# Kernel optimization log

Hardware: AMD Instinct MI355X
Metric: run time of the kernel (lower is better)

The kernel has to match this reference:

```python
import math, functools
import jax, jax.numpy as jnp
from jax import lax

D_MODEL = 1024
BATCH = 16
SEQ = 2048
DEPTH = 2
DEC_BATCH = 16
DEC_SEQ = 16
PAST_LEN = 2048

CHUNK = 64
HEAD_DIM = 64
N_MIXERS = 2
A_HEADS = 16
A_LEFT_CHUNKS = 8
A_REL_CLIP = 128
B_Q_HEADS = 16
B_KV_HEADS = 4
B_WINDOW = 128
B_LEFT_CHUNKS = B_WINDOW // CHUNK
D_FF = 2816
ROPE_THETA = 10000.0
LN_EPS = 1e-5
DEEPNORM_ALPHA = (2.0 * DEPTH) ** 0.25
DEEPNORM_BETA = (8.0 * DEPTH) ** -0.25
N_A_LAYERS = (DEPTH + 1) // 2
N_B_LAYERS = DEPTH // 2


def _layer_norm(x, g, b):
    xf = x.astype(jnp.float32)
    mu = jnp.mean(xf, axis=-1, keepdims=True)
    var = jnp.mean(jnp.square(xf - mu), axis=-1, keepdims=True)
    y = (xf - mu) * lax.rsqrt(var + LN_EPS) * g.astype(jnp.float32) + b.astype(jnp.float32)
    return y.astype(x.dtype)


def _post_norm(x, sub, g, b):
    return _layer_norm(DEEPNORM_ALPHA * x + sub, g, b)


def _swiglu(x, w_in, w_down):
    gate, up = jnp.split(x @ w_in, 2, axis=-1)
    return (jax.nn.silu(gate) * up) @ w_down


def _rope(x, pos):
    half = HEAD_DIM // 2
    inv = ROPE_THETA ** (-jnp.arange(half, dtype=jnp.float32) / half)
    ang = pos.astype(jnp.float32)[:, None] * inv[None, :]
    cos = jnp.cos(ang)[None, :, None, :]
    sin = jnp.sin(ang)[None, :, None, :]
    xf = x.astype(jnp.float32)
    x1, x2 = xf[..., :half], xf[..., half:]
    return jnp.concatenate([x1 * cos - x2 * sin, x2 * cos + x1 * sin], axis=-1).astype(x.dtype)


def _split_qkv(h, hq, hkv):
    bsz, t, _ = h.shape
    q, k, v = jnp.split(h, [hq * HEAD_DIM, (hq + hkv) * HEAD_DIM], axis=-1)
    return (q.reshape(bsz, t, hq, HEAD_DIM), k.reshape(bsz, t, hkv, HEAD_DIM),
            v.reshape(bsz, t, hkv, HEAD_DIM))


def _rel_bias(table, q_off, k_off):
    rel = jnp.clip(q_off[:, None] - k_off[None, :], -A_REL_CLIP, A_REL_CLIP) + A_REL_CLIP
    return table.astype(jnp.float32)[:, rel][:, None]


def _attend(q, k, v, valid, bias, sinks):
    s = jnp.einsum("bqhgd,bkhd->bhgqk", q, k, preferred_element_type=jnp.float32) * (HEAD_DIM ** -0.5)
    if bias is not None:
        s = s + bias
    if valid is not None:
        s = jnp.where(valid, s, -jnp.inf)
    if sinks is None:
        p = jax.nn.softmax(s, axis=-1)
    else:
        sk = sinks.astype(jnp.float32)[None, :, :, None, None]
        m = jnp.maximum(jnp.max(s, axis=-1, keepdims=True), sk)
        e = jnp.exp(s - m)
        p = e / (jnp.sum(e, axis=-1, keepdims=True) + jnp.exp(sk - m))
    return jnp.einsum("bhgqk,bkhd->bqhgd", p.astype(v.dtype), v)


def _band_attention(q, k, v, n_left, bias, sinks):
    bsz, s_len, hkv, g, hd = q.shape
    n_chunks = s_len // CHUNK
    pad = n_left * CHUNK
    band = pad + CHUNK
    kp = jnp.pad(k, ((0, 0), (pad, 0), (0, 0), (0, 0)))
    vp = jnp.pad(v, ((0, 0), (pad, 0), (0, 0), (0, 0)))
    qc = jnp.moveaxis(q.reshape(bsz, n_chunks, CHUNK, hkv, g, hd), 1, 0)
    offs = jnp.arange(band) - pad

    def one_chunk(args):
        c, qb = args
        start = c * CHUNK
        kb = lax.dynamic_slice_in_dim(kp, start, band, axis=1)
        vb = lax.dynamic_slice_in_dim(vp, start, band, axis=1)
        valid = (start + offs >= 0)[None, :]
        return _attend(qb, kb, vb, valid, bias, sinks)

    out = lax.map(one_chunk, (jnp.arange(n_chunks), qc))
    return jnp.moveaxis(out, 0, 1).reshape(bsz, s_len, hkv * g * hd)


def _mixer_a_prompt(x, w_qkv, w_o, table):
    bsz, s_len, _ = x.shape
    q, k, v = _split_qkv(x @ w_qkv, A_HEADS, A_HEADS)
    pad = A_LEFT_CHUNKS * CHUNK
    bias = _rel_bias(table, jnp.arange(CHUNK), jnp.arange(pad + CHUNK) - pad)
    o = _band_attention(q.reshape(bsz, s_len, A_HEADS, 1, HEAD_DIM), k, v, A_LEFT_CHUNKS, bias, None)
    keep = min(pad, s_len)
    return o @ w_o, k[:, s_len - keep:], v[:, s_len - keep:]


def _mixer_a_step(x, w_qkv, w_o, table, k_cache, v_cache):
    bsz, t, _ = x.shape
    q, k, v = _split_qkv(x @ w_qkv, A_HEADS, A_HEADS)
    lc = k_cache.shape[1]
    kk = jnp.concatenate([k_cache, k], axis=1)
    vv = jnp.concatenate([v_cache, v], axis=1)
    bias = _rel_bias(table, jnp.arange(t), jnp.arange(lc + t) - lc)
    o = _attend(q.reshape(bsz, t, A_HEADS, 1, HEAD_DIM), kk, vv, None, bias, None)
    return o.reshape(bsz, t, A_HEADS * HEAD_DIM) @ w_o, k, v


def _mixer_b_prompt(x, w_qkv, w_o, sinks):
    bsz, s_len, _ = x.shape
    q, k, v = _split_qkv(x @ w_qkv, B_Q_HEADS, B_KV_HEADS)
    pos = jnp.arange(s_len)
    q, k = _rope(q, pos), _rope(k, pos)
    g = B_Q_HEADS // B_KV_HEADS
    o = _band_attention(q.reshape(bsz, s_len, B_KV_HEADS, g, HEAD_DIM), k, v, B_LEFT_CHUNKS,
                        None, sinks.reshape(B_KV_HEADS, g))
    keep = min(B_WINDOW, s_len)
    return o @ w_o, k[:, s_len - keep:], v[:, s_len - keep:]


def _mixer_b_step(x, w_qkv, w_o, sinks, k_cache, v_cache):
    bsz, t, _ = x.shape
    q, k, v = _split_qkv(x @ w_qkv, B_Q_HEADS, B_KV_HEADS)
    pos = PAST_LEN + jnp.arange(t)
    q, k = _rope(q, pos), _rope(k, pos)
    g = B_Q_HEADS // B_KV_HEADS
    kk = jnp.concatenate([k_cache, k], axis=1)
    vv = jnp.concatenate([v_cache, v], axis=1)
    o = _attend(q.reshape(bsz, t, B_KV_HEADS, g, HEAD_DIM), kk, vv, None, None,
                sinks.reshape(B_KV_HEADS, g))
    return o.reshape(bsz, t, B_Q_HEADS * HEAD_DIM) @ w_o, k, v


def _macaron_layer(x, i, mixer, ln_g, ln_b, w_ffn_in, w_ffn_down):
    x = _post_norm(x, 0.5 * _swiglu(x, w_ffn_in[i, 0], w_ffn_down[i, 0]), ln_g[i, 0], ln_b[i, 0])
    m, k_new, v_new = mixer(x)
    x = _post_norm(x, m, ln_g[i, 1], ln_b[i, 1])
    x = _post_norm(x, 0.5 * _swiglu(x, w_ffn_in[i, 1], w_ffn_down[i, 1]), ln_g[i, 2], ln_b[i, 2])
    return x, k_new, v_new


def setup_inputs(seed: int = 0) -> dict:
    key = jax.random.key(seed)
    ks = jax.random.split(key, 16)
    f32 = jnp.float32

    def nrm(k, shape, scale):
        return scale * jax.random.normal(k, shape, f32)

    la = min(A_LEFT_CHUNKS * CHUNK, PAST_LEN)
    lb = min(B_WINDOW, PAST_LEN)
    qkv_b_cols = (B_Q_HEADS + 2 * B_KV_HEADS) * HEAD_DIM
    return {
        "x_prompt": nrm(ks[0], (BATCH, SEQ, D_MODEL), 1.0),
        "x_sample": nrm(ks[1], (DEC_BATCH, DEC_SEQ, D_MODEL), 1.0),
        "cache_a_k": nrm(ks[2], (N_A_LAYERS, DEC_BATCH, la, A_HEADS, HEAD_DIM), 1.0),
        "cache_a_v": nrm(ks[3], (N_A_LAYERS, DEC_BATCH, la, A_HEADS, HEAD_DIM), 1.0),
        "cache_b_k": nrm(ks[4], (N_B_LAYERS, DEC_BATCH, lb, B_KV_HEADS, HEAD_DIM), 1.0),
        "cache_b_v": nrm(ks[5], (N_B_LAYERS, DEC_BATCH, lb, B_KV_HEADS, HEAD_DIM), 1.0),
        "ln_g": 1.0 + nrm(ks[6], (DEPTH, 3, D_MODEL), 0.02),
        "ln_b": nrm(ks[7], (DEPTH, 3, D_MODEL), 0.02),
        "w_ffn_in": nrm(ks[8], (DEPTH, 2, D_MODEL, 2 * D_FF), D_MODEL ** -0.5),
        "w_ffn_down": nrm(ks[9], (DEPTH, 2, D_FF, D_MODEL), DEEPNORM_BETA * D_FF ** -0.5),
        "w_qkv_a": nrm(ks[10], (N_A_LAYERS, D_MODEL, 3 * A_HEADS * HEAD_DIM), D_MODEL ** -0.5),
        "w_o_a": nrm(ks[11], (N_A_LAYERS, A_HEADS * HEAD_DIM, D_MODEL),
                     DEEPNORM_BETA * (A_HEADS * HEAD_DIM) ** -0.5),
        "rel_bias_a": nrm(ks[12], (N_A_LAYERS, A_HEADS, 2 * A_REL_CLIP + 1), 0.5),
        "w_qkv_b": nrm(ks[13], (N_B_LAYERS, D_MODEL, qkv_b_cols), D_MODEL ** -0.5),
        "w_o_b": nrm(ks[14], (N_B_LAYERS, B_Q_HEADS * HEAD_DIM, D_MODEL),
                     DEEPNORM_BETA * (B_Q_HEADS * HEAD_DIM) ** -0.5),
        "sinks_b": nrm(ks[15], (N_B_LAYERS, B_Q_HEADS), 1.0),
    }


def reference(x_prompt, x_sample, cache_a_k, cache_a_v, cache_b_k, cache_b_v,
              ln_g, ln_b, w_ffn_in, w_ffn_down, w_qkv_a, w_o_a, rel_bias_a,
              w_qkv_b, w_o_b, sinks_b):
    xp, xs = x_prompt, x_sample
    ak_p, av_p, bk_p, bv_p = [], [], [], []
    ak_s, av_s, bk_s, bv_s = [], [], [], []
    for i in range(DEPTH):
        j = i // N_MIXERS
        if i % N_MIXERS == 0:
            mix_p = functools.partial(_mixer_a_prompt, w_qkv=w_qkv_a[j], w_o=w_o_a[j], table=rel_bias_a[j])
            mix_s = functools.partial(_mixer_a_step, w_qkv=w_qkv_a[j], w_o=w_o_a[j], table=rel_bias_a[j],
                                      k_cache=cache_a_k[j], v_cache=cache_a_v[j])
        else:
            mix_p = functools.partial(_mixer_b_prompt, w_qkv=w_qkv_b[j], w_o=w_o_b[j], sinks=sinks_b[j])
            mix_s = functools.partial(_mixer_b_step, w_qkv=w_qkv_b[j], w_o=w_o_b[j], sinks=sinks_b[j],
                                      k_cache=cache_b_k[j], v_cache=cache_b_v[j])
        xp, kp_new, vp_new = _macaron_layer(xp, i, mix_p, ln_g, ln_b, w_ffn_in, w_ffn_down)
        xs, ks_new, vs_new = _macaron_layer(xs, i, mix_s, ln_g, ln_b, w_ffn_in, w_ffn_down)
        if i % N_MIXERS == 0:
            ak_p.append(kp_new); av_p.append(vp_new); ak_s.append(ks_new); av_s.append(vs_new)
        else:
            bk_p.append(kp_new); bv_p.append(vp_new); bk_s.append(ks_new); bv_s.append(vs_new)
    return (xp, xs,
            jnp.stack(ak_p), jnp.stack(av_p), jnp.stack(bk_p), jnp.stack(bv_p),
            jnp.stack(ak_s), jnp.stack(av_s), jnp.stack(bk_s), jnp.stack(bv_s))
```

## Files before the change

### kernel.hip

```cpp
#include <hip/hip_runtime.h>
#include <hip/hip_cooperative_groups.h>
#include <cstdio>
#include <cstdint>
namespace cg = cooperative_groups;
namespace pg8 {
#define PG8_LAS __attribute__((address_space(3)))
typedef unsigned short bf16_t;
typedef short bf16x8 __attribute__((ext_vector_type(8)));
typedef float f32x4 __attribute__((ext_vector_type(4)));
typedef unsigned u32x4 __attribute__((ext_vector_type(4)));
constexpr int BM = 256, BK = 64, HALF = 128, HTB = HALF * BK * 2  , STAGE_BYTES = 8 * HTB, NXCD = 8, WGM = 8;

__host__ __device__ __forceinline__ int lds_byte(int r, int c) { const int st = (r >> 4) * 2 + (c >> 5), rr = r & 15, cc = c & 31, ob = rr * 64 + cc * 2; return st * 1024 + (ob ^ (((ob >> 9) & 1) << 5)); }
__host__ __device__ __forceinline__ void stage_rc(int b, int& R, int& C) { const int st = b / 1024, sb = b % 1024, swz = sb ^ (((sb >> 9) & 1) << 5); R = (st >> 1) * 16 + swz / 64; C = (st & 1) * 32 + (swz % 64) / 2; }
__host__ __device__ __forceinline__ int perm32(int rho) { const int n = rho >> 4, i = rho & 15; return 8 * (i >> 2) + 4 * n + (i & 3); }

struct Unit { int pm, pn; };
struct Gemm { const bf16_t* A; const bf16_t* Bt; int M, N, K; };

struct StaticOrder {
    int nM, nN, nwg, G, c;
    __host__ __device__ void init(int M, int N, int G_, int c_) { nM = M / BM; nN = N / BM; nwg = nM * nN; G = G_; c = c_; }
    __host__ __device__ bool next(int i, Unit& u) const {
        const long L = (long)i * G + c; if (L >= nwg) return false;
// ... 338 lines not shown
                } else {
                    const int kc = hit * 64 + dlo;
                    if (!sample) {
                        *(u32x2*)(cx.Kp + (unsigned)row * 256 + kc) = pk4(lo); *(u32x2*)(cx.Kp + (unsigned)row * 256 + kc + 32) = pk4(hi);
                        if (pos >= 1920) { float* o = okp + ((unsigned)(b * 128 + pos - 1920) * 256 + kc); *(f32x4*)o = lo; *(f32x4*)(o + 32) = hi; }
                    } else {
                        bf16_t* kd = cx.Ks + ((unsigned)(b * 160 + 128 + pos) * 256 + kc); *(u32x2*)kd = pk4(lo); *(u32x2*)(kd + 32) = pk4(hi);
                        float* o = oks + ((unsigned)(b * 16 + pos) * 256 + kc); *(f32x4*)o = lo; *(f32x4*)(o + 32) = hi;
                    }
                }
            }
        } else {
#pragma unroll
            for (int bj = 0; bj < 2; ++bj)
#pragma unroll
                for (int n = 0; n < 2; ++n) {
                    const int hc = bj * 128 + wc * 32 + n * 16 + 4 * fq, kvh = hc >> 6, d = hc & 63;
                    const f32x4 v = (va[bj][n] - mean * *(const f32x4*)(cx.c1 + ns0 + bj * 128 + n * 16)) * rstd + *(const f32x4*)(cx.c2 + ns0 + bj * 128 + n * 16);
                    if (!sample) {
                        bf16_t* vt = cx.Vtp + ((unsigned)((b * 4 + kvh) * 64 + d) * 2048 + pos);
#pragma unroll
                        for (int j = 0; j < 4; ++j) vt[(unsigned)j * 2048] = (bf16_t)f2bf(v[j]);
                        if (pos >= 1920) *(f32x4*)(ovp + ((unsigned)(b * 128 + pos - 1920) * 256 + hc)) = v;
                    } else {
                        bf16_t* vt = cx.Vts + ((unsigned)((b * 4 + kvh) * 64 + d) * 160 + 128 + pos);
#pragma unroll
                        for (int j = 0; j < 4; ++j) vt[(unsigned)j * 160] = (bf16_t)f2bf(v[j]);
                        *(f32x4*)(ovs + ((unsigned)(b * 16 + pos) * 256 + hc)) = v;
                    }
                }
        }
    }
    PG8_EPI_WALK()
};

template <class Epi>
__device__ __forceinline__ void small_gemm(PG8_LAS unsigned char* lds, const bf16_t* A, const bf16_t* Bt, int N, int K, const Epi& E) {
    typedef float f32x16 __attribute__((ext_vector_type(16)));
    int tid_o = threadIdx.x; asm volatile("" : "+v"(tid_o));
    const int tid = tid_o, wid = __builtin_amdgcn_readfirstlane(tid >> 6), lane = tid & 63, r = lane & 31, h = lane >> 5;
    const int ntiles = 8 * (N / 64), ks = K / 8;
    PG8_LAS float* part = (PG8_LAS float*)lds;
    const typename Epi::Ctx cx = E.ctx();
    for (int tile = blockIdx.x; tile < ntiles; tile += gridDim.x) {
        const int tm = tile & 7, tn = tile >> 3, pn = tn >> 2, wc = tn & 3;
        const bf16_t* ap = A + (size_t)(MP + tm * 32 + r) * K + wid * ks + 8 * h;
        const bf16_t* bp0 = Bt + (size_t)(pn * 256 + wc * 32 + r) * K + wid * ks + 8 * h;
        const bf16_t* bp1 = bp0 + (size_t)128 * K;
        f32x16 acc0, acc1;
#pragma unroll
        for (int i = 0; i < 16; ++i) { acc0[i] = 0.f; acc1[i] = 0.f; }
#pragma unroll 2
        for (int k0 = 0; k0 < ks; k0 += 16) {
            const bf16x8 a = *(const bf16x8*)(ap + k0), b0 = *(const bf16x8*)(bp0 + k0), b1 = *(const bf16x8*)(bp1 + k0);
            acc0 = __builtin_amdgcn_mfma_f32_32x32x16_bf16(b0, a, acc0, 0, 0, 0);
            acc1 = __builtin_amdgcn_mfma_f32_32x32x16_bf16(b1, a, acc1, 0, 0, 0);
        }
#pragma unroll
        for (int g = 0; g < 4; ++g) {
            *(PG8_LAS f32x4*)(part + ((wid * 2 + 0) * 32 + r) * 36 + 8 * g + 4 * h) = (f32x4){acc0[4 * g], acc0[4 * g + 1], acc0[4 * g + 2], acc0[4 * g + 3]};
            *(PG8_LAS f32x4*)(part + ((wid * 2 + 1) * 32 + r) * 36 + 8 * g + 4 * h) = (f32x4){acc1[4 * g], acc1[4 * g + 1], acc1[4 * g + 2], acc1[4 * g + 3]};
        }
        __syncthreads();
        if (wid < 2) {
            const int fr = lane & 15, fq = lane >> 4, rr = wid * 16 + fr;
            f32x4 v[2][2];
#pragma unroll
            for (int bj = 0; bj < 2; ++bj)
#pragma unroll
                for (int n = 0; n < 2; ++n) {
                    f32x4 s = *(const PG8_LAS f32x4*)(part + ((0 * 2 + bj) * 32 + rr) * 36 + 16 * n + 4 * fq);
#pragma unroll
                    for (int w = 1; w < 8; ++w) s += *(const PG8_LAS f32x4*)(part + ((w * 2 + bj) * 32 + rr) * 36 + 16 * n + 4 * fq);
                    v[bj][n] = s;
                }
            E.row_op(cx, 128, pn, wc, MP + tm * 32 + rr, fq, v);
        }
        __syncthreads();
    }
}
}
template <bool MODE_A>
__device__ __forceinline__ void attn_wave(const bf16_t* Qrow0, int ldq, int nq, const bf16_t* Kb, int ldk, const bf16_t* Vt, int ldv,
                                          int kt0, int kt1, int nvalid, int qpos0, const float* tab, float sink, bf16_t* Orow0, int ldo, int lane) {
    const int r = lane & 31, h = lane >> 5;
    const int qr = r < nq ? r : nq - 1;
    bf16x8 qf[4];
#pragma unroll
    for (int s = 0; s < 4; ++s) qf[s] = *(const bf16x8*)(Qrow0 + (size_t)qr * ldq + 16 * s + 8 * h);
    const int pr = (r & ~12) | ((r & 4) << 1) | ((r & 8) >> 1);
    f32x16 O0, O1;
#pragma unroll
    for (int i = 0; i < 16; ++i) { O0[i] = 0.f; O1[i] = 0.f; }
    float mrun = MODE_A ? -1e30f : sink * LOG2E;
    float l = MODE_A ? 0.f : (h == 0 ? 1.f : 0.f);
    const float SC = 0.125f * LOG2E;
    const float tconst = MODE_A ? tab[256] * LOG2E : 0.f;
    for (int kt = kt0; kt < kt1; ++kt) {
        const int k0 = kt * 32;
        const bf16_t* kp = Kb + (size_t)(k0 + pr) * ldk + 8 * h;
        bf16x8 kf[4], vf[2][2];
#pragma unroll
        for (int s = 0; s < 4; ++s) kf[s] = *(const bf16x8*)(kp + 16 * s);
#pragma unroll
        for (int dt = 0; dt < 2; ++dt)
#pragma unroll
            for (int s = 0; s < 2; ++s) vf[dt][s] = *(const bf16x8*)(Vt + (size_t)(dt * 32 + r) * ldv + k0 + 16 * s + 8 * h);
        f32x16 S;
#pragma unroll
        for (int i = 0; i < 16; ++i) S[i] = 0.f;
#pragma unroll
        for (int s = 0; s < 4; ++s) S = __builtin_amdgcn_mfma_f32_32x32x16_bf16(kf[s], qf[s], S, 0, 0, 0);
        float t[16];
        const int qp = qpos0 + r;
        const bool farblk = MODE_A && (qpos0 - (k0 + 31) >= 128);
        float mx = -1e30f;
#pragma unroll
        for (int i = 0; i < 16; ++i) {
            const int key = k0 + 16 * (i >> 3) + 8 * h + (i & 7);
            float bias = 0.f;
            if (MODE_A) {
                if (farblk) bias = tconst;
                else { int rel = qp - key; rel = rel < -128 ? -128 : (rel > 128 ? 128 : rel); bias = tab[rel + 128] * LOG2E; }
            }
            float v = S[i] * SC + bias;
            if (key >= nvalid) v = -1e30f;
            t[i] = v; mx = fmaxf(mx, v);
        }
        mx = fmaxf(mx, __shfl_xor(mx, 32));
        const float mnew = fmaxf(mrun, mx);
        const float alpha = __builtin_amdgcn_exp2f(mrun - mnew);
        mrun = mnew;
        float ps = 0.f;
#pragma unroll
        for (int i = 0; i < 16; ++i) { t[i] = __builtin_amdgcn_exp2f(t[i] - mnew); ps += t[i]; }
        l = l * alpha + ps;
#pragma unroll
        for (int i = 0; i < 16; ++i) { O0[i] *= alpha; O1[i] *= alpha; }
        bf16x8 pf[2];
#pragma unroll
        for (int s = 0; s < 2; ++s) {
            u32x4 w; w.x = pg8::cvt_pk_bf16(t[8 * s + 0], t[8 * s + 1]); w.y = pg8::cvt_pk_bf16(t[8 * s + 2], t[8 * s + 3]);
            w.z = pg8::cvt_pk_bf16(t[8 * s + 4], t[8 * s + 5]); w.w = pg8::cvt_pk_bf16(t[8 * s + 6], t[8 * s + 7]);
            pf[s] = __builtin_bit_cast(bf16x8, w);
        }
        O0 = __builtin_amdgcn_mfma_f32_32x32x16_bf16(vf[0][0], pf[0], O0, 0, 0, 0);
        O0 = __builtin_amdgcn_mfma_f32_32x32x16_bf16(vf[0][1], pf[1], O0, 0, 0, 0);
        O1 = __builtin_amdgcn_mfma_f32_32x32x16_bf16(vf[1][0], pf[0], O1, 0, 0, 0);
        O1 = __builtin_amdgcn_mfma_f32_32x32x16_bf16(vf[1][1], pf[1], O1, 0, 0, 0);
    }
    l += __shfl_xor(l, 32);
    const float inv = 1.0f / l;
    if (r < nq) {
        bf16_t* op = Orow0 + (size_t)r * ldo + 4 * h;
#pragma unroll
        for (int g = 0; g < 4; ++g) {
            f32x4 a = (f32x4){O0[4 * g], O0[4 * g + 1], O0[4 * g + 2], O0[4 * g + 3]} * inv;
            f32x4 b = (f32x4){O1[4 * g], O1[4 * g + 1], O1[4 * g + 2], O1[4 * g + 3]} * inv;
            *(u32x2*)(op + 8 * g) = pk4(a);
            *(u32x2*)(op + 32 + 8 * g) = pk4(b);
        }
    }
}

__device__ __forceinline__ void prep_weight_item(const float* W, int K, int N, int cb0, int cb1, const float* g, const float* b, bf16_t* Bt, int row0, float* c1, float* c2,
                                                 LAS float* scr, int lane) {
    const int c = lane & 31, col = c < 16 ? cb0 + c : cb1 + c - 16;
    float a1 = 0.f, a2 = 0.f;
    for (int k0 = 0; k0 < K; k0 += 64) {
#pragma unroll 8
        for (int i = 0; i < 32; ++i) {
            const int kk = 2 * i + (lane >> 5);
            const float w = W[(size_t)(k0 + kk) * N + col];
            float v = w;
            if (g) { v = w * g[k0 + kk]; a2 += w * b[k0 + kk]; }
            v = bfround(v); a1 += v;
            scr[kk * 33 + c] = v;
        }
        asm volatile("s_waitcnt lgkmcnt(0)" ::: "memory");
        const int c8 = lane & 7;
#pragma unroll
        for (int j = 0; j < 4; ++j) {
            const int n = (lane >> 3) + 8 * j; const LAS float* s = scr + (8 * c8) * 33 + n;
            u32x4 o;
            o.x = (__builtin_bit_cast(unsigned, s[0 * 33]) >> 16) | (__builtin_bit_cast(unsigned, s[1 * 33]) & 0xffff0000u);
            o.y = (__builtin_bit_cast(unsigned, s[2 * 33]) >> 16) | (__builtin_bit_cast(unsigned, s[3 * 33]) & 0xffff0000u);
            o.z = (__builtin_bit_cast(unsigned, s[4 * 33]) >> 16) | (__builtin_bit_cast(unsigned, s[5 * 33]) & 0xffff0000u);
            o.w = (__builtin_bit_cast(unsigned, s[6 * 33]) >> 16) | (__builtin_bit_cast(unsigned, s[7 * 33]) & 0xffff0000u);
            *(u32x4*)(Bt + (size_t)(row0 + n) * K + k0 + 8 * c8) = o;
        }
        asm volatile("s_waitcnt lgkmcnt(0)" ::: "memory");
    }
    a1 += __shfl_xor(a1, 32); a2 += __shfl_xor(a2, 32);
    if (c1 && lane < 32) { c1[row0 + c] = a1; c2[row0 + c] = a2; }
}
constexpr int N_PHASES = 16;
#include <cstdint>
#include <cstdlib>
#include <vector>

#include <cstdint>
#include <cstdlib>
#include <vector>

#define XB_TMO      128
#define XB_XCNT(j)  (256  + 64 * (j))
#define XB_XSUB(j)  (1280 + 64 * (j))
#define XB_XGEN(j)  (2304 + 64 * (j))
#define XB_TOP      3328
#define XB_TOPGEN   3392
#define XCD_BAR_WORDS 3456
#define XB_SPIN_CAP (1u << 18)

__device__ __forceinline__ unsigned xb_ld(unsigned* p)              { return __hip_atomic_load(p, __ATOMIC_RELAXED, __HIP_MEMORY_SCOPE_AGENT); }
__device__ __forceinline__ unsigned xb_add(unsigned* p, unsigned v) { return __hip_atomic_fetch_add(p, v, __ATOMIC_RELAXED, __HIP_MEMORY_SCOPE_AGENT); }
__device__ __forceinline__ unsigned xb_xcc_id() { return (unsigned)__builtin_amdgcn_s_getreg((3 << 11) | 20) & 0xFu; }
#define XB_SPIN(cond, bar) do { unsigned _sp = 0; while (cond) { __builtin_amdgcn_s_sleep(1); \
    if ((++_sp & 255u) == 0u) { if (xb_ld(&(bar)[XB_TMO])) break; if (_sp > XB_SPIN_CAP) { atomicAdd(&(bar)[XB_TMO], 1u); break; } } } } while (0)

struct XcdBarrier {
    unsigned* bar; unsigned x;
    volatile LAS unsigned* st;
};

__device__ __forceinline__ XcdBarrier xcd_barrier_post(unsigned* bar, volatile LAS unsigned* st) {
    XcdBarrier b; b.bar = bar; b.x = xb_xcc_id(); b.st = st;
    if (threadIdx.x == 0) (void)xb_add(&bar[XB_XCNT(b.x)], 1u);
    return b;
}
__device__ __forceinline__ void xcd_barrier_complete(unsigned* bar, unsigned x, unsigned& nloc, unsigned& nx) {
    const unsigned G = gridDim.x * gridDim.y * gridDim.z;
    unsigned sum, cnt, mine, sp = 0u;
    for (;;) {
        sum = 0u; cnt = 0u; mine = 0u;
#pragma unroll
        for (unsigned j = 0; j < 16; ++j) { const unsigned c = xb_ld(&bar[XB_XCNT(j)]); sum += c; cnt += (c > 0u) ? 1u : 0u; mine = (j == x) ? c : mine; }
        if (sum == G) break;
        __builtin_amdgcn_s_sleep(1);
        if ((++sp & 255u) == 0u) { if (xb_ld(&bar[XB_TMO])) break; if (sp > XB_SPIN_CAP) { atomicAdd(&bar[XB_TMO], 1u); break; } }
    }
    nloc = mine > 0u ? mine : 1u; nx = cnt > 0u ? cnt : 1u;
}

__device__ __forceinline__ void xcd_barrier(const XcdBarrier& b) {
    asm volatile("s_waitcnt vmcnt(0)" ::: "memory");
    __syncthreads();
    if (threadIdx.x == 0) {
        unsigned* bar = b.bar;
        __builtin_amdgcn_s_waitcnt(0);
        unsigned nloc = b.st[0], nx = b.st[1];
        if (nloc == 0u) { xcd_barrier_complete(bar, b.x, nloc, nx); b.st[0] = nloc; b.st[1] = nx; }
        const unsigned old = xb_add(&bar[XB_XSUB(b.x)], 1u);
        const unsigned gen = old / nloc;
        if (old + 1u == (gen + 1u) * nloc) {
            __builtin_amdgcn_fence(__ATOMIC_RELEASE, "agent");
            asm volatile("s_waitcnt vmcnt(0)" ::: "memory");
            const unsigned og = xb_add(&bar[XB_TOP], 1u);
            const unsigned tg = og / nx;
            if (og + 1u == (tg + 1u) * nx) xb_add(&bar[XB_TOPGEN], 1u);
            else XB_SPIN(xb_ld(&bar[XB_TOPGEN]) == tg, bar);
            __builtin_amdgcn_fence(__ATOMIC_ACQUIRE, "agent");
            xb_add(&bar[XB_XGEN(b.x)], 1u);
            asm volatile("s_waitcnt vmcnt(0)" ::: "memory");
        } else {
            XB_SPIN(xb_ld(&bar[XB_XGEN(b.x)]) == gen, bar);
            __builtin_amdgcn_fence(__ATOMIC_ACQUIRE, "agent");
            asm volatile("s_waitcnt vmcnt(0)" ::: "memory");
        }
    }
    __syncthreads();
}


__device__ const double ROPE_INV[32] = {1.0, 0.7498942093324559, 0.5623413251903491, 0.4216965034285822, 0.31622776601683794, 0.23713737056616552, 0.1778279410038923, 0.1333521432163324, 0.1,
    0.07498942093324558, 0.05623413251903491, 0.042169650342858224, 0.03162277660168379, 0.023713737056616554, 0.01778279410038923, 0.01333521432163324, 0.01, 0.007498942093324558,
    0.005623413251903491, 0.004216965034285823, 0.0031622776601683794, 0.0023713737056616554, 0.0017782794100389228, 0.001333521432163324, 0.001, 0.0007498942093324559, 0.0005623413251903491,
    0.00042169650342858224, 0.00031622776601683794, 0.00023713737056616554, 0.00017782794100389227, 0.0001333521432163324};


#define AIN(i) ((const float*)get_args()->in[i])
#define x_p AIN(0)
#define x_s AIN(1)
#define cak AIN(2)
#define cav AIN(3)
#define cbk AIN(4)
#define cbv AIN(5)
#define ln_g AIN(6)
#define ln_b AIN(7)
#define w_in AIN(8)
#define w_dn AIN(9)
#define w_qkva AIN(10)
#define w_oa AIN(11)
#define relb AIN(12)
#define w_qkvb AIN(13)
#define w_ob AIN(14)
#define sinks AIN(15)
#define out ((float*)get_args()->out)
#define WSP ((unsigned char*)get_args()->ws)
#define Win ((bf16_t*)(WSP + WS_WIN))
#define Wdn ((bf16_t*)(WSP + WS_WDN))
#define Wqkva ((bf16_t*)(WSP + WS_WQKVA))
#define Woa ((bf16_t*)(WSP + WS_WOA))
#define Wqkvb ((bf16_t*)(WSP + WS_WQKVB))
#define Wob ((bf16_t*)(WSP + WS_WOB))
#define misc ((float*)(WSP + WS_MISC))
#define stA ((float*)(WSP + WS_STA))
#define stB ((float*)(WSP + WS_STB))
#define Zb ((bf16_t*)(WSP + WS_ZB))
#define Ksa ((bf16_t*)(WSP + WS_KSA))
#define Vtsa ((bf16_t*)(WSP + WS_VTSA))
#define Ksb ((bf16_t*)(WSP + WS_KSB))
#define Vtsb ((bf16_t*)(WSP + WS_VTSB))
#define Hb ((bf16_t*)(WSP + WS_BIG))
#define Qb ((bf16_t*)(WSP + WS_BIG))
#define Kpb ((bf16_t*)(WSP + WS_BIG + BIG_K))
#define Vtpb ((bf16_t*)(WSP + WS_BIG + BIG_VT))
#define rope (misc + MC_ROPE)
__global__ void __launch_bounds__(512, 2) fwd_kernel(Args args) {
    extern __shared__ __attribute__((aligned(16))) unsigned char lds_raw[];
    LAS unsigned char* lds = (LAS unsigned char*)lds_raw;
    cg::grid_group grid = cg::this_grid();
    const int tid = threadIdx.x, lane = tid & 63, wave = __builtin_amdgcn_readfirstlane(tid >> 6);
    const int G = gridDim.x, bid = blockIdx.x;
    if (tid < 4) ((LAS unsigned*)(lds + 131072))[tid] = 0u;
    __syncthreads();
    const XcdBarrier xbar = xcd_barrier_post((unsigned*)WSP, (volatile LAS unsigned*)(lds + 131072));
    const int lo = args.ph_lo, hi = args.ph_hi;
#define IN(k) (lo <= (k) && (k) < hi)
#ifndef PROBE_DUP
#define PROBE_DUP 0
#endif
#define SEAM(k) do { if (IN(k) && IN((k) + 1)) { if ((k) == 0) grid.sync(); else { xcd_barrier(xbar); if (PROBE_DUP & 1) xcd_barrier(xbar); } } } while (0)

    if (IN(0))
#pragma unroll 1
    for (int rep = 0; rep < ((PROBE_DUP & 8) ? 2 : 1); ++rep) {
        const int gw = bid * 8 + wave, NGW = G * 8;
        const long gt = (long)bid * 512 + tid, NGT = (long)G * 512;
        LAS float* scr = (LAS float*)(lds + wave * 16384);
        for (int it = gw; it < 1040; it += NGW) {
            int r = it;
            if (r < 704) { const int w = r / 176, grp = r % 176;
                const int lnidx = (w == 1) ? 1 : (w == 2) ? 2 : 4;
                const float* g = (w == 0) ? nullptr : ln_g + lnidx * DM; const float* b = (w == 0) ? nullptr : ln_b + lnidx * DM;
                prep_weight_item(w_in + (size_t)w * DM * 2 * FF, DM, 2 * FF, grp * 16, FF + grp * 16, g, b, Win + (size_t)w * 2 * FF * DM, grp * 32,
                                 misc + MC_WIN + w * 2 * 5632, misc + MC_WIN + w * 2 * 5632 + 5632, scr, lane);
                continue; }
            r -= 704;
            if (r < 128) { const int w = r / 32, grp = r % 32;
                prep_weight_item(w_dn + (size_t)w * FF * DM, FF, DM, grp * 32, grp * 32 + 16, nullptr, nullptr, Wdn + (size_t)w * DM * FF, grp * 32, nullptr, nullptr, scr, lane);
                continue; }
            r -= 128;
            if (r < 96) { prep_weight_item(w_qkva, DM, 3072, r * 32, r * 32 + 16, ln_g + 0 * DM, ln_b + 0 * DM, Wqkva, r * 32, misc + MC_QKVA, misc + MC_QKVA + 3072, scr, lane); continue; }
            r -= 96;
            if (r < 32) { prep_weight_item(w_oa, DM, DM, r * 32, r * 32 + 16, nullptr, nullptr, Woa, r * 32, nullptr, nullptr, scr, lane); continue; }
            r -= 32;
            if (r < 48) { int cb0, cb1; if (r < 40) { cb0 = (r >> 1) * 64 + 16 * (r & 1); cb1 = cb0 + 32; } else { cb0 = r * 32; cb1 = cb0 + 16; }
                prep_weight_item(w_qkvb, DM, 1536, cb0, cb1, ln_g + 3 * DM, ln_b + 3 * DM, Wqkvb, r * 32, misc + MC_QKVB, misc + MC_QKVB + 1536, scr, lane); continue; }
            r -= 48;
            prep_weight_item(w_ob, DM, DM, r * 32, r * 32 + 16, nullptr, nullptr, Wob, r * 32, nullptr, nullptr, scr, lane);
        }
        for (long i = gt; i < (long)MT * 128; i += NGT) {
            const int row = (int)(i >> 7), c8 = (int)(i & 127);
            const float* src = (row < MP ? x_p + (size_t)row * DM : x_s + (size_t)(row - MP) * DM) + c8 * 8;
            const f32x4 a = *(const f32x4*)src, b = *(const f32x4*)(src + 4);
            u32x4 o; o.x = pk2(a[0], a[1]); o.y = pk2(a[2], a[3]); o.z = pk2(b[0], b[1]); o.w = pk2(b[2], b[3]);
            *(u32x4*)(Zb + (size_t)row * DM + c8 * 8) = o;
        }
        for (long i = gt; i < 2064 * 32; i += NGT) {
            const int pos = (int)(i >> 5), fi = (int)(i & 31);
            const double a = (double)pos * ROPE_INV[fi];
            const double n = __builtin_floor(a * 0.15915494309189535);
            const float rr = (float)__builtin_fma(-n, 6.283185307179586, a);
            rope[2 * i] = cosf(rr); rope[2 * i + 1] = sinf(rr);
        }
        for (long i = gt; i < 16L * 544 * 128; i += NGT) {
            const int c8 = (int)(i & 127); const int bp = (int)(i >> 7); const int b = bp / 544, pos = bp % 544;
            u32x4 o = (u32x4){0u, 0u, 0u, 0u};
            if (pos < 512) { const float* src = cak + ((size_t)(b * 512 + pos) * DM + c8 * 8); const f32x4 a = *(const f32x4*)src, c = *(const f32x4*)(src + 4);
                o.x = pk2(a[0], a[1]); o.y = pk2(a[2], a[3]); o.z = pk2(c[0], c[1]); o.w = pk2(c[2], c[3]); }
            if (pos < 512 || pos >= 528) *(u32x4*)(Ksa + (size_t)bp * DM + c8 * 8) = o;
        }
        for (long i = gt; i < 16L * 16 * 68 * 64; i += NGT) {
            const int d = (int)(i & 63); long t = i >> 6; const int p8 = (int)(t % 68); t /= 68; const int h = (int)(t & 15), b = (int)(t >> 4);
            u32x4 o = (u32x4){0u, 0u, 0u, 0u};
            if (p8 < 64) { float v[8];
#pragma unroll
                for (int e = 0; e < 8; ++e) v[e] = cav[((size_t)(b * 512 + p8 * 8 + e) * 16 + h) * 64 + d];
                o.x = pk2(v[0], v[1]); o.y = pk2(v[2], v[3]); o.z = pk2(v[4], v[5]); o.w = pk2(v[6], v[7]); }
            if (p8 < 64 || p8 >= 66) *(u32x4*)(Vtsa + ((size_t)((b * 16 + h) * 64 + d) * 544 + p8 * 8)) = o;
        }
        for (long i = gt; i < 16L * 160 * 32; i += NGT) {
            const int c8 = (int)(i & 31); const int bp = (int)(i >> 5); const int b = bp / 160, pos = bp % 160;
            u32x4 o = (u32x4){0u, 0u, 0u, 0u};
            if (pos < 128) { const float* src = cbk + ((size_t)(b * 128 + pos) * 256 + c8 * 8); const f32x4 a = *(const f32x4*)src, c = *(const f32x4*)(src + 4);
                o.x = pk2(a[0], a[1]); o.y = pk2(a[2], a[3]); o.z = pk2(c[0], c[1]); o.w = pk2(c[2], c[3]); }
            if (pos < 128 || pos >= 144) *(u32x4*)(Ksb + (size_t)bp * 256 + c8 * 8) = o;
        }
        for (long i = gt; i < 16L * 4 * 20 * 64; i += NGT) {
            const int d = (int)(i & 63); long t = i >> 6; const int p8 = (int)(t % 20); t /= 20; const int h = (int)(t & 3), b = (int)(t >> 2);
            u32x4 o = (u32x4){0u, 0u, 0u, 0u};
            if (p8 < 16) { float v[8];
#pragma unroll
                for (int e = 0; e < 8; ++e) v[e] = cbv[((size_t)(b * 128 + p8 * 8 + e) * 4 + h) * 64 + d];
                o.x = pk2(v[0], v[1]); o.y = pk2(v[2], v[3]); o.z = pk2(v[4], v[5]); o.w = pk2(v[6], v[7]); }
            if (p8 < 16 || p8 >= 18) *(u32x4*)(Vtsb + ((size_t)((b * 4 + h) * 64 + d) * 160 + p8 * 8)) = o;
        }
    }
    SEAM(0);

#pragma unroll 1
    for (int s = 0; s < 14; ++s) {
        if (IN(s + 1)) {
            const int L = s / 7, k = s % 7;
            const int c = 3 * L + (k > 1) + (k > 4);
            if (false) {}
#ifndef NO_SW
            else if (k == 0 || k == 5)
#pragma unroll 1
            for (int rep = 0; rep < ((PROBE_DUP & 2) ? 2 : 1); ++rep) {
                const int w = 2 * L + (k == 5);
                pg8::Gemm g{Zb, Win + (size_t)w * 2 * FF * DM, MP, 2 * FF, DM}; pg8::StaticOrder S; S.init(MP, 2 * FF, G, bid);
                pg8::EpiSwiglu E{w, c};
                pg8::small_gemm<pg8::EpiSwiglu>(lds, g.A, g.Bt, g.N, g.K, E);
                pg8::gemm_phase<pg8::EpiSwiglu, pg8::StaticOrder, true, true>(lds, g, S, E);
            }
#endif
#ifndef NO_RES
            else if (k == 1 || k == 6 || k == 4) {
                const bool wo = (k == 4);
                const bf16_t* Bt = wo ? (L == 0 ? Woa : Wob) : Wdn + (size_t)(2 * L + (k == 6)) * DM * FF;
                pg8::Gemm g{wo ? Qb : Hb, Bt, MP, DM, wo ? DM : FF}; pg8::StaticOrder S; S.init(MP, DM, G, bid);
                pg8::EpiResid E{c, wo ? 1.0f : 0.5f};
                pg8::small_gemm<pg8::EpiResid>(lds, g.A, g.Bt, g.N, g.K, E);
                pg8::gemm_phase<pg8::EpiResid, pg8::StaticOrder, true, true>(lds, g, S, E);
            }
#endif
#ifndef NO_QKV
            else if (k == 2)
#pragma unroll 1
            for (int rep = 0; rep < ((PROBE_DUP & 8) ? 2 : 1); ++rep) {
                if (L == 0) {
                    pg8::Gemm g{Zb, Wqkva, MP, 3072, DM}; pg8::StaticOrder S; S.init(MP, 3072, G, bid);
                    pg8::EpiQkvA E{c};
                    pg8::small_gemm<pg8::EpiQkvA>(lds, g.A, g.Bt, g.N, g.K, E);
                    pg8::gemm_phase<pg8::EpiQkvA, pg8::StaticOrder, true, true>(lds, g, S, E);
                } else {
                    pg8::Gemm g{Zb, Wqkvb, MP, 1536, DM}; pg8::StaticOrder S; S.init(MP, 1536, G, bid);
                    pg8::EpiQkvB E{c};
                    pg8::small_gemm<pg8::EpiQkvB>(lds, g.A, g.Bt, g.N, g.K, E);
                    pg8::gemm_phase<pg8::EpiQkvB, pg8::StaticOrder, true, true>(lds, g, S, E);
                }
            }
#endif
#ifndef NO_ATT
            else
#pragma unroll 1
            for (int rep = 0; rep < ((PROBE_DUP & 4) ? 2 : 1); ++rep) {
                bf16_t* Ob = ((PROBE_DUP & 4) && rep == 0) ? (bf16_t*)(WSP + 400 * MiB) : Qb;
                int lane_o = threadIdx.x & 63; asm volatile("" : "+v"(lane_o)); const int lane = lane_o;
                for (int bu = bid; bu < 2048 + 32; bu += G) {
                    if (L == 0) {
                        if (bu < 2048) { const int b = bu >> 7, h = (bu >> 3) & 15, chunk = (bu & 7) * 4 + (wave >> 1), half = wave & 1;
                            const size_t row0 = (size_t)b * 2048 + chunk * 64 + half * 32;
                            attn_wave<true>(Qb + row0 * DM + h * 64, DM, 32, Kpb + (size_t)b * 2048 * DM + h * 64, DM, Vtpb + (size_t)((b * 16 + h) * 64) * 2048, 2048,
                                            (chunk > 8 ? chunk - 8 : 0) * 2, (chunk + 1) * 2, 1 << 30, chunk * 64 + half * 32, relb + h * 257, 0.f, Ob + row0 * DM + h * 64, DM, lane);
                        } else { const int wu = (bu - 2048) * 8 + wave, b = wu >> 4, h = wu & 15; const size_t row0 = (size_t)MP + b * 16;
                            attn_wave<true>(Qb + row0 * DM + h * 64, DM, 16, Ksa + (size_t)b * 544 * DM + h * 64, DM, Vtsa + (size_t)((b * 16 + h) * 64) * 544, 544,
                                            0, 17, 528, 512, relb + h * 257, 0.f, Ob + row0 * DM + h * 64, DM, lane);
                        }
                    } else {
                        if (bu < 2048) { const int b = bu >> 7, kvh = (bu >> 5) & 3, chunk = bu & 31, qh = kvh * 4 + (wave >> 1), half = wave & 1;
                            const size_t row0 = (size_t)b * 2048 + chunk * 64 + half * 32;
                            attn_wave<false>(Qb + row0 * DM + qh * 64, DM, 32, Kpb + (size_t)b * 2048 * 256 + kvh * 64, 256, Vtpb + (size_t)((b * 4 + kvh) * 64) * 2048, 2048,
                                             (chunk > 2 ? chunk - 2 : 0) * 2, (chunk + 1) * 2, 1 << 30, 0, nullptr, sinks[qh], Ob + row0 * DM + qh * 64, DM, lane);
                        } else { const int wu = (bu - 2048) * 8 + wave, b = wu >> 4, qh = wu & 15, kvh = qh >> 2; const size_t row0 = (size_t)MP + b * 16;
                            attn_wave<false>(Qb + row0 * DM + qh * 64, DM, 16, Ksb + (size_t)b * 160 * 256 + kvh * 64, 256, Vtsb + (size_t)((b * 4 + kvh) * 64) * 160, 160,
                                             0, 5, 144, 0, nullptr, sinks[qh], Ob + row0 * DM + qh * 64, DM, lane);
                        }
                    }
                }
            }
#endif
        }
        SEAM(s + 1);
    }
    if (IN(15)) {
        const int gw = bid * 8 + wave, NGW = G * 8;
        const float* g = ln_g + 5 * DM; const float* b = ln_b + 5 * DM;
        f32x4 gv[4], bv[4];
#pragma unroll
        for (int j = 0; j < 4; ++j) { gv[j] = *(const f32x4*)(g + 4 * lane + 256 * j); bv[j] = *(const f32x4*)(b + 4 * lane + 256 * j); }
        for (int row = gw; row < MT; row += NGW) {
            float* zr = out + (size_t)row * DM + 4 * lane;
            f32x4 v[4]; float s = 0.f;
#pragma unroll
            for (int j = 0; j < 4; ++j) { v[j] = *(const f32x4*)(zr + 256 * j); s += (v[j][0] + v[j][1]) + (v[j][2] + v[j][3]); }
            const float mean = wave_sum(s) * (1.0f / DM); float s2 = 0.f;
#pragma unroll
            for (int j = 0; j < 4; ++j) { v[j] = v[j] - mean; s2 += (v[j][0] * v[j][0] + v[j][1] * v[j][1]) + (v[j][2] * v[j][2] + v[j][3] * v[j][3]); }
            const float rstd = 1.0f / sqrtf(wave_sum(s2) * (1.0f / DM) + 1e-5f);
#pragma unroll
            for (int j = 0; j < 4; ++j) *(f32x4*)(zr + 256 * j) = v[j] * rstd * gv[j] + bv[j];
        }
    }
#undef IN
#undef SEAM
}

#undef AIN
#undef x_p
#undef x_s
#undef cak
#undef cav
#undef cbk
#undef cbv
#undef ln_g
#undef ln_b
#undef w_in
#undef w_dn
#undef w_qkva
#undef w_oa
#undef relb
#undef w_qkvb
#undef w_ob
#undef sinks
#undef out
#undef WSP
#undef Win
#undef Wdn
#undef Wqkva
#undef Woa
#undef Wqkvb
#undef Wob
#undef misc
#undef stA
#undef stB
#undef Zb
#undef Ksa
#undef Vtsa
#undef Ksb
#undef Vtsb
#undef Hb
#undef Qb
#undef Kpb
#undef Vtpb
#undef rope
#ifndef N_LAUNCH_MODE
#define N_LAUNCH_MODE 1
#endif
extern "C" void kernel_launch(void* const* d_in, const int* in_sizes, int n_in, void* d_out, int out_size, void* d_ws, size_t ws_size, hipStream_t stream) {
    static int grid = 0;
    if (grid == 0) {
        if (n_in != 16 || ws_size < WS_END || (size_t)out_size != OUT_END) { fprintf(stderr, "kernel_launch: unexpected problem (n_in %d, out %d, ws %zu)\n", n_in, out_size, ws_size); grid = -1; return; }
        int dev = 0, cus = 0, per_cu = 0;
        (void)hipGetDevice(&dev); (void)hipDeviceGetAttribute(&cus, hipDeviceAttributeMultiprocessorCount, dev);
        if (hipFuncSetAttribute((const void*)fwd_kernel, hipFuncAttributeMaxDynamicSharedMemorySize, LDS_BYTES) != hipSuccess) { fprintf(stderr, "kernel_launch: hipFuncSetAttribute failed\n"); grid = -1; return; }
        if (hipOccupancyMaxActiveBlocksPerMultiprocessor(&per_cu, (const void*)fwd_kernel, 512, LDS_BYTES) != hipSuccess || per_cu < 1) { fprintf(stderr, "kernel_launch: occupancy query gave %d\n", per_cu); per_cu = 1; }
        (void)hipGetLastError();
        grid = cus * per_cu;
        fprintf(stderr, "kernel_launch: grid %d (cus %d x %d)\n", grid, cus, per_cu);
    }
    if (grid < 0) return;
    if (hipMemsetAsync(d_ws, 0, 16384, stream) != hipSuccess) { fprintf(stderr, "kernel_launch: memset failed\n"); return; }
    Args a{};
    for (int i = 0; i < 16; ++i) a.in[i] = (const float*)d_in[i];
    a.out = (float*)d_out; a.ws = (unsigned char*)d_ws;
    if (N_LAUNCH_MODE == 1) {
        a.ph_lo = 0; a.ph_hi = N_PHASES;
        void* kargs[] = {&a};
        hipError_t e = hipLaunchCooperativeKernel((const void*)fwd_kernel, dim3(grid), dim3(512), kargs, LDS_BYTES, stream);
        if (e != hipSuccess) fprintf(stderr, "cooperative launch failed: %s (grid %d)\n", hipGetErrorString(e), grid);
    } else {
        for (int p = 0; p < N_PHASES; ++p) { a.ph_lo = p; a.ph_hi = p + 1; hipLaunchKernelGGL(fwd_kernel, dim3(grid), dim3(512), LDS_BYTES, stream, a); }
    }
}
```

Measured before the change: 4.410 ms.

## Pipeline attention K/V loads, stage bias table in LDS, split weight prep over K

The attention wave loop now double-buffers its K/V fragment loads, so the next tile's global loads are issued before the current tile's MFMA and softmax work. The relative-position bias table is pre-scaled by log2(e) and copied into per-wave LDS instead of being gathered from global memory on every score. The weight-preparation phase is split into K-chunks to create more work items, and the column sums are accumulated with atomics. That needs an extra memset of the misc workspace, and it adds atomic traffic and more register pressure in the attention loop.

```diff
diff --git a/kernel.hip b/kernel.hip
--- a/kernel.hip
+++ b/kernel.hip
@@ -444,9 +444,14 @@
 }
 template <bool MODE_A>
 __device__ __forceinline__ void attn_wave(const bf16_t* Qrow0, int ldq, int nq, const bf16_t* Kb, int ldk, const bf16_t* Vt, int ldv,
-                                          int kt0, int kt1, int nvalid, int qpos0, const float* tab, float sink, bf16_t* Orow0, int ldo, int lane) {
+                                          int kt0, int kt1, int nvalid, int qpos0, const float* tabg, LAS float* tab, float sink, bf16_t* Orow0, int ldo, int lane) {
     const int r = lane & 31, h = lane >> 5;
     const int qr = r < nq ? r : nq - 1;
+    if (MODE_A) {
+#pragma unroll
+        for (int i = 0; i < 5; ++i) { const int idx = lane + 64 * i; if (idx < 257) tab[idx] = tabg[idx] * LOG2E; }
+        asm volatile("s_waitcnt vmcnt(0) lgkmcnt(0)" ::: "memory");
+    }
     bf16x8 qf[4];
 #pragma unroll
     for (int s = 0; s < 4; ++s) qf[s] = *(const bf16x8*)(Qrow0 + (size_t)qr * ldq + 16 * s + 8 * h);
@@ -457,60 +462,47 @@
     float mrun = MODE_A ? -1e30f : sink * LOG2E;
     float l = MODE_A ? 0.f : (h == 0 ? 1.f : 0.f);
     const float SC = 0.125f * LOG2E;
-    const float tconst = MODE_A ? tab[256] * LOG2E : 0.f;
-    for (int kt = kt0; kt < kt1; ++kt) {
-        const int k0 = kt * 32;
-        const bf16_t* kp = Kb + (size_t)(k0 + pr) * ldk + 8 * h;
-        bf16x8 kf[4], vf[2][2];
-#pragma unroll
-        for (int s = 0; s < 4; ++s) kf[s] = *(const bf16x8*)(kp + 16 * s);
-#pragma unroll
-        for (int dt = 0; dt < 2; ++dt)
-#pragma unroll
-            for (int s = 0; s < 2; ++s) vf[dt][s] = *(const bf16x8*)(Vt + (size_t)(dt * 32 + r) * ldv + k0 + 16 * s + 8 * h);
-        f32x16 S;
-#pragma unroll
-        for (int i = 0; i < 16; ++i) S[i] = 0.f;
-#pragma unroll
-        for (int s = 0; s < 4; ++s) S = __builtin_amdgcn_mfma_f32_32x32x16_bf16(kf[s], qf[s], S, 0, 0, 0);
-        float t[16];
-        const int qp = qpos0 + r;
-        const bool farblk = MODE_A && (qpos0 - (k0 + 31) >= 128);
-        float mx = -1e30f;
-#pragma unroll
-        for (int i = 0; i < 16; ++i) {
-            const int key = k0 + 16 * (i >> 3) + 8 * h + (i & 7);
-            float bias = 0.f;
-            if (MODE_A) {
-                if (farblk) bias = tconst;
-                else { int rel = qp - key; rel = rel < -128 ? -128 : (rel > 128 ? 128 : rel); bias = tab[rel + 128] * LOG2E; }
-            }
-            float v = S[i] * SC + bias;
-            if (key >= nvalid) v = -1e30f;
-            t[i] = v; mx = fmaxf(mx, v);
-        }
-        mx = fmaxf(mx, __shfl_xor(mx, 32));
-        const float mnew = fmaxf(mrun, mx);
-        const float alpha = __builtin_amdgcn_exp2f(mrun - mnew);
-        mrun = mnew;
-        float ps = 0.f;
-#pragma unroll
-        for (int i = 0; i < 16; ++i) { t[i] = __builtin_amdgcn_exp2f(t[i] - mnew); ps += t[i]; }
-        l = l * alpha + ps;
-#pragma unroll
-        for (int i = 0; i < 16; ++i) { O0[i] *= alpha; O1[i] *= alpha; }
-        bf16x8 pf[2];
-#pragma unroll
-        for (int s = 0; s < 2; ++s) {
-            u32x4 w; w.x = pg8::cvt_pk_bf16(t[8 * s + 0], t[8 * s + 1]); w.y = pg8::cvt_pk_bf16(t[8 * s + 2], t[8 * s + 3]);
-            w.z = pg8::cvt_pk_bf16(t[8 * s + 4], t[8 * s + 5]); w.w = pg8::cvt_pk_bf16(t[8 * s + 6], t[8 * s + 7]);
-            pf[s] = __builtin_bit_cast(bf16x8, w);
-        }
-        O0 = __builtin_amdgcn_mfma_f32_32x32x16_bf16(vf[0][0], pf[0], O0, 0, 0, 0);
-        O0 = __builtin_amdgcn_mfma_f32_32x32x16_bf16(vf[0][1], pf[1], O0, 0, 0, 0);
-        O1 = __builtin_amdgcn_mfma_f32_32x32x16_bf16(vf[1][0], pf[0], O1, 0, 0, 0);
-        O1 = __builtin_amdgcn_mfma_f32_32x32x16_bf16(vf[1][1], pf[1], O1, 0, 0, 0);
-    }
+    const float tconst = MODE_A ? tab[256] : 0.f;
+    const bf16_t* kbase = Kb + (size_t)pr * ldk + 8 * h;
+    const bf16_t* vbase = Vt + (size_t)r * ldv + 8 * h;
+#define ATT_LOAD(kt_, kf_, vf_) do { const int k0_ = (kt_) * 32; const bf16_t* kp_ = kbase + (size_t)k0_ * ldk; \
+        _Pragma("unroll") for (int s = 0; s < 4; ++s) kf_[s] = *(const bf16x8*)(kp_ + 16 * s); \
+        _Pragma("unroll") for (int dt = 0; dt < 2; ++dt) _Pragma("unroll") for (int s = 0; s < 2; ++s) vf_[dt][s] = *(const bf16x8*)(vbase + (size_t)(dt * 32) * ldv + k0_ + 16 * s); } while (0)
+#define ATT_COMPUTE(kt_, kf_, vf_) do { const int k0 = (kt_) * 32; \
+        f32x16 S; _Pragma("unroll") for (int i = 0; i < 16; ++i) S[i] = 0.f; \
+        _Pragma("unroll") for (int s = 0; s < 4; ++s) S = __builtin_amdgcn_mfma_f32_32x32x16_bf16(kf_[s], qf[s], S, 0, 0, 0); \
+        float t[16]; const int qp = qpos0 + r; \
+        const bool farblk = MODE_A && (qpos0 - (k0 + 31) >= 128); \
+        float mx = -1e30f; \
+        _Pragma("unroll") for (int i = 0; i < 16; ++i) { \
+            const int key = k0 + 16 * (i >> 3) + 8 * h + (i & 7); float bias = 0.f; \
+            if (MODE_A) { if (farblk) bias = tconst; else { int rel = qp - key; rel = rel < -128 ? -128 : (rel > 128 ? 128 : rel); bias = tab[rel + 128]; } } \
+            float v = S[i] * SC + bias; if (key >= nvalid) v = -1e30f; t[i] = v; mx = fmaxf(mx, v); } \
+        mx = fmaxf(mx, __shfl_xor(mx, 32)); \
+        const float mnew = fmaxf(mrun, mx); const float alpha = __builtin_amdgcn_exp2f(mrun - mnew); mrun = mnew; \
+        float ps = 0.f; \
+        _Pragma("unroll") for (int i = 0; i < 16; ++i) { t[i] = __builtin_amdgcn_exp2f(t[i] - mnew); ps += t[i]; } \
+        l = l * alpha + ps; \
+        _Pragma("unroll") for (int i = 0; i < 16; ++i) { O0[i] *= alpha; O1[i] *= alpha; } \
+        bf16x8 pf[2]; \
+        _Pragma("unroll") for (int s = 0; s < 2; ++s) { u32x4 w; w.x = pg8::cvt_pk_bf16(t[8 * s + 0], t[8 * s + 1]); w.y = pg8::cvt_pk_bf16(t[8 * s + 2], t[8 * s + 3]); \
+            w.z = pg8::cvt_pk_bf16(t[8 * s + 4], t[8 * s + 5]); w.w = pg8::cvt_pk_bf16(t[8 * s + 6], t[8 * s + 7]); pf[s] = __builtin_bit_cast(bf16x8, w); } \
+        O0 = __builtin_amdgcn_mfma_f32_32x32x16_bf16(vf_[0][0], pf[0], O0, 0, 0, 0); O0 = __builtin_amdgcn_mfma_f32_32x32x16_bf16(vf_[0][1], pf[1], O0, 0, 0, 0); \
+        O1 = __builtin_amdgcn_mfma_f32_32x32x16_bf16(vf_[1][0], pf[0], O1, 0, 0, 0); O1 = __builtin_amdgcn_mfma_f32_32x32x16_bf16(vf_[1][1], pf[1], O1, 0, 0, 0); } while (0)
+    bf16x8 kfa[4], vfa[2][2], kfb[4], vfb[2][2];
+    ATT_LOAD(kt0, kfa, vfa);
+    for (int kt = kt0; kt < kt1; kt += 2) {
+        const int kn1 = kt + 1 < kt1 ? kt + 1 : kt;
+        ATT_LOAD(kn1, kfb, vfb);
+        ATT_COMPUTE(kt, kfa, vfa);
+        if (kt + 1 < kt1) {
+            const int kn2 = kt + 2 < kt1 ? kt + 2 : kt + 1;
+            ATT_LOAD(kn2, kfa, vfa);
+            ATT_COMPUTE(kt + 1, kfb, vfb);
+        }
+    }
+#undef ATT_LOAD
+#undef ATT_COMPUTE
     l += __shfl_xor(l, 32);
     const float inv = 1.0f / l;
     if (r < nq) {
@@ -526,10 +518,10 @@
 }
 
 __device__ __forceinline__ void prep_weight_item(const float* W, int K, int N, int cb0, int cb1, const float* g, const float* b, bf16_t* Bt, int row0, float* c1, float* c2,
-                                                 LAS float* scr, int lane) {
+                                                 LAS float* scr, int lane, int kbeg, int kend) {
     const int c = lane & 31, col = c < 16 ? cb0 + c : cb1 + c - 16;
     float a1 = 0.f, a2 = 0.f;
-    for (int k0 = 0; k0 < K; k0 += 64) {
+    for (int k0 = kbeg; k0 < kend; k0 += 64) {
 #pragma unroll 8
         for (int i = 0; i < 32; ++i) {
             const int kk = 2 * i + (lane >> 5);
@@ -554,7 +546,7 @@
         asm volatile("s_waitcnt lgkmcnt(0)" ::: "memory");
     }
     a1 += __shfl_xor(a1, 32); a2 += __shfl_xor(a2, 32);
-    if (c1 && lane < 32) { c1[row0 + c] = a1; c2[row0 + c] = a2; }
+    if (c1 && lane < 32) { atomicAdd(c1 + row0 + c, a1); atomicAdd(c2 + row0 + c, a2); }
 }
 constexpr int N_PHASES = 16;
 #include <cstdint>
@@ -700,27 +692,28 @@
         const int gw = bid * 8 + wave, NGW = G * 8;
         const long gt = (long)bid * 512 + tid, NGT = (long)G * 512;
         LAS float* scr = (LAS float*)(lds + wave * 16384);
-        for (int it = gw; it < 1040; it += NGW) {
+        for (int it = gw; it < 5056; it += NGW) {
             int r = it;
-            if (r < 704) { const int w = r / 176, grp = r % 176;
+            if (r < 2816) { const int w = r / 704, grp = (r % 704) >> 2, kc = r & 3;
                 const int lnidx = (w == 1) ? 1 : (w == 2) ? 2 : 4;
                 const float* g = (w == 0) ? nullptr : ln_g + lnidx * DM; const float* b = (w == 0) ? nullptr : ln_b + lnidx * DM;
-                prep_weight_item(w_in + (size_t)w * DM * 2 * FF, DM, 2 * FF, grp * 16, FF + grp * 16, g, b, Win + (size_t)w * 2 * FF * DM, grp * 32,
-                                 misc + MC_WIN + w * 2 * 5632, misc + MC_WIN + w * 2 * 5632 + 5632, scr, lane);
+                float* c1 = (w == 0) ? nullptr : misc + MC_WIN + w * 2 * 5632;
+                prep_weight_item(w_in + (size_t)w * DM * 2 * FF, DM, 2 * FF, grp * 16, FF + grp * 16, g, b, Win + (size_t)w * 2 * FF * DM, grp * 32, c1, c1 + 5632, scr, lane, kc * 256, kc * 256 + 256);
                 continue; }
-            r -= 704;
-            if (r < 128) { const int w = r / 32, grp = r % 32;
-                prep_weight_item(w_dn + (size_t)w * FF * DM, FF, DM, grp * 32, grp * 32 + 16, nullptr, nullptr, Wdn + (size_t)w * DM * FF, grp * 32, nullptr, nullptr, scr, lane);
+            r -= 2816;
+            if (r < 1408) { const int w = r / 352, grp = (r % 352) / 11, kc = r % 11;
+                prep_weight_item(w_dn + (size_t)w * FF * DM, FF, DM, grp * 32, grp * 32 + 16, nullptr, nullptr, Wdn + (size_t)w * DM * FF, grp * 32, nullptr, nullptr, scr, lane, kc * 256, kc * 256 + 256);
                 continue; }
-            r -= 128;
-            if (r < 96) { prep_weight_item(w_qkva, DM, 3072, r * 32, r * 32 + 16, ln_g + 0 * DM, ln_b + 0 * DM, Wqkva, r * 32, misc + MC_QKVA, misc + MC_QKVA + 3072, scr, lane); continue; }
+            r -= 1408;
+            const int kc = r & 3; r >>= 2;
+            if (r < 96) { prep_weight_item(w_qkva, DM, 3072, r * 32, r * 32 + 16, ln_g + 0 * DM, ln_b + 0 * DM, Wqkva, r * 32, misc + MC_QKVA, misc + MC_QKVA + 3072, scr, lane, kc * 256, kc * 256 + 256); continue; }
             r -= 96;
-            if (r < 32) { prep_weight_item(w_oa, DM, DM, r * 32, r * 32 + 16, nullptr, nullptr, Woa, r * 32, nullptr, nullptr, scr, lane); continue; }
+            if (r < 32) { prep_weight_item(w_oa, DM, DM, r * 32, r * 32 + 16, nullptr, nullptr, Woa, r * 32, nullptr, nullptr, scr, lane, kc * 256, kc * 256 + 256); continue; }
             r -= 32;
             if (r < 48) { int cb0, cb1; if (r < 40) { cb0 = (r >> 1) * 64 + 16 * (r & 1); cb1 = cb0 + 32; } else { cb0 = r * 32; cb1 = cb0 + 16; }
-                prep_weight_item(w_qkvb, DM, 1536, cb0, cb1, ln_g + 3 * DM, ln_b + 3 * DM, Wqkvb, r * 32, misc + MC_QKVB, misc + MC_QKVB + 1536, scr, lane); continue; }
+                prep_weight_item(w_qkvb, DM, 1536, cb0, cb1, ln_g + 3 * DM, ln_b + 3 * DM, Wqkvb, r * 32, misc + MC_QKVB, misc + MC_QKVB + 1536, scr, lane, kc * 256, kc * 256 + 256); continue; }
             r -= 48;
-            prep_weight_item(w_ob, DM, DM, r * 32, r * 32 + 16, nullptr, nullptr, Wob, r * 32, nullptr, nullptr, scr, lane);
+            prep_weight_item(w_ob, DM, DM, r * 32, r * 32 + 16, nullptr, nullptr, Wob, r * 32, nullptr, nullptr, scr, lane, kc * 256, kc * 256 + 256);
         }
         for (long i = gt; i < (long)MT * 128; i += NGT) {
             const int row = (int)(i >> 7), c8 = (int)(i & 127);
@@ -826,19 +819,19 @@
                         if (bu < 2048) { const int b = bu >> 7, h = (bu >> 3) & 15, chunk = (bu & 7) * 4 + (wave >> 1), half = wave & 1;
                             const size_t row0 = (size_t)b * 2048 + chunk * 64 + half * 32;
                             attn_wave<true>(Qb + row0 * DM + h * 64, DM, 32, Kpb + (size_t)b * 2048 * DM + h * 64, DM, Vtpb + (size_t)((b * 16 + h) * 64) * 2048, 2048,
-                                            (chunk > 8 ? chunk - 8 : 0) * 2, (chunk + 1) * 2, 1 << 30, chunk * 64 + half * 32, relb + h * 257, 0.f, Ob + row0 * DM + h * 64, DM, lane);
+                                            (chunk > 8 ? chunk - 8 : 0) * 2, (chunk + 1) * 2, 1 << 30, chunk * 64 + half * 32, relb + h * 257, (LAS float*)(lds + wave * 2048), 0.f, Ob + row0 * DM + h * 64, DM, lane);
                         } else { const int wu = (bu - 2048) * 8 + wave, b = wu >> 4, h = wu & 15; const size_t row0 = (size_t)MP + b * 16;
                             attn_wave<true>(Qb + row0 * DM + h * 64, DM, 16, Ksa + (size_t)b * 544 * DM + h * 64, DM, Vtsa + (size_t)((b * 16 + h) * 64) * 544, 544,
-                                            0, 17, 528, 512, relb + h * 257, 0.f, Ob + row0 * DM + h * 64, DM, lane);
+                                            0, 17, 528, 512, relb + h * 257, (LAS float*)(lds + wave * 2048), 0.f, Ob + row0 * DM + h * 64, DM, lane);
                         }
                     } else {
                         if (bu < 2048) { const int b = bu >> 7, kvh = (bu >> 5) & 3, chunk = bu & 31, qh = kvh * 4 + (wave >> 1), half = wave & 1;
                             const size_t row0 = (size_t)b * 2048 + chunk * 64 + half * 32;
                             attn_wave<false>(Qb + row0 * DM + qh * 64, DM, 32, Kpb + (size_t)b * 2048 * 256 + kvh * 64, 256, Vtpb + (size_t)((b * 4 + kvh) * 64) * 2048, 2048,
-                                             (chunk > 2 ? chunk - 2 : 0) * 2, (chunk + 1) * 2, 1 << 30, 0, nullptr, sinks[qh], Ob + row0 * DM + qh * 64, DM, lane);
+                                             (chunk > 2 ? chunk - 2 : 0) * 2, (chunk + 1) * 2, 1 << 30, 0, nullptr, nullptr, sinks[qh], Ob + row0 * DM + qh * 64, DM, lane);
                         } else { const int wu = (bu - 2048) * 8 + wave, b = wu >> 4, qh = wu & 15, kvh = qh >> 2; const size_t row0 = (size_t)MP + b * 16;
                             attn_wave<false>(Qb + row0 * DM + qh * 64, DM, 16, Ksb + (size_t)b * 160 * 256 + kvh * 64, 256, Vtsb + (size_t)((b * 4 + kvh) * 64) * 160, 160,
-                                             0, 5, 144, 0, nullptr, sinks[qh], Ob + row0 * DM + qh * 64, DM, lane);
+                                             0, 5, 144, 0, nullptr, nullptr, sinks[qh], Ob + row0 * DM + qh * 64, DM, lane);
                         }
                     }
                 }
@@ -925,6 +918,7 @@
     }
     if (grid < 0) return;
     if (hipMemsetAsync(d_ws, 0, 16384, stream) != hipSuccess) { fprintf(stderr, "kernel_launch: memset failed\n"); return; }
+    if (hipMemsetAsync((char*)d_ws + WS_MISC, 0, (size_t)MC_ROPE * 4, stream) != hipSuccess) { fprintf(stderr, "kernel_launch: memset failed\n"); return; }
     Args a{};
     for (int i = 0; i < 16; ++i) a.in[i] = (const float*)d_in[i];
     a.out = (float*)d_out; a.ws = (unsigned char*)d_ws;
```

Result: no change. 4.374 ms (-0.8%).
